# Kernel optimization log

Measured on AMD Instinct MI355X. Metric: run time of the kernel, lower is better.

The kernel has to match this reference:

```python
"""One inference step (DEPTH layers) of a hybrid streaming encoder, run for two request groups that share one set of weights.

Layer (pre-RMSNorm, plain residual adds):
  x <- x + 1/2 * SwiGLU_1(RMSNorm(x))                       macaron half-step FFN
  h  = RMSNorm(x);  P = h @ w_in   (one combined input projection; columns split into
       [B_gate | C_gate | x_in] for the short-conv mixer, [q | k | v] for the
       stick-breaking mixer, [g_A | g_B] per-channel branch gates)
  A  = (B_gate * causal_depthwise_conv3(C_gate * x_in)) @ w_conv_out      (D_MODEL wide)
  Bb = stick_breaking_attention(q, k, v) @ w_attn_out                      (D_MODEL wide)
  x <- x + (sigmoid(g_A) * A + sigmoid(g_B) * Bb) @ w_o                     (one output projection)
  x <- x + 1/2 * SwiGLU_2(RMSNorm(x))
final RMSNorm.

Inputs:
  x_prompt   (BATCH, SEQ, D_MODEL)          first SEQ frames of BATCH new streams, positions 0..SEQ-1
  x_sample   (DEC_BATCH, DEC_SEQ, D_MODEL)  next frames of running streams, positions PAST_LEN..PAST_LEN+DEC_SEQ-1
  cache_k    (DEPTH, DEC_BATCH, PAST_LEN, N_HEADS, HEAD_DIM)   stick-breaking keys of the cached frames
  cache_v    (DEPTH, DEC_BATCH, PAST_LEN, N_HEADS, HEAD_DIM)   stick-breaking values of the cached frames
  state_conv (DEPTH, DEC_BATCH, CONV_W-1, D_CONV)              last 2 conv-input rows (C_gate * x_in)
  layer weights with a leading DEPTH axis; norm_final (D_MODEL,)
Output tuple:
  (y_prompt    (BATCH, SEQ, D_MODEL),
   y_sample    (DEC_BATCH, DEC_SEQ, D_MODEL),
   k_prompt    (DEPTH, BATCH, SEQ, N_HEADS, HEAD_DIM),
   v_prompt    (DEPTH, BATCH, SEQ, N_HEADS, HEAD_DIM),
   conv_prompt (DEPTH, BATCH, CONV_W-1, D_CONV),
   k_sample    (DEPTH, DEC_BATCH, DEC_SEQ, N_HEADS, HEAD_DIM),
   v_sample    (DEPTH, DEC_BATCH, DEC_SEQ, N_HEADS, HEAD_DIM),
   conv_sample (DEPTH, DEC_BATCH, CONV_W-1, D_CONV))
"""
import jax, jax.numpy as jnp
from jax import lax

D_MODEL = 2048
BATCH = 4
SEQ = 2048
DEPTH = 1
DEC_BATCH = 16
DEC_SEQ = 16
PAST_LEN = 2048

N_HEADS = 8
HEAD_DIM = 128
D_ATTN = N_HEADS * HEAD_DIM
D_CONV = 1024
CONV_W = 3
D_FF = 5632
Q_BLOCK = 128
EPS = 1e-6
FFN_SCALE = 0.5
SPLIT_POINTS = (D_CONV, 2 * D_CONV, 3 * D_CONV,
                3 * D_CONV + D_ATTN, 3 * D_CONV + 2 * D_ATTN, 3 * D_CONV + 3 * D_ATTN,
                3 * D_CONV + 3 * D_ATTN + D_MODEL)
D_IN = 3 * D_CONV + 3 * D_ATTN + 2 * D_MODEL


def _rmsnorm(x, g):
    xf = x.astype(jnp.float32)
    y = xf * lax.rsqrt(jnp.mean(xf * xf, axis=-1, keepdims=True) + EPS)
    return (y * g.astype(jnp.float32)).astype(x.dtype)


def _swiglu(x, w_gate_up, w_down):
    gu = jnp.einsum("btd,df->btf", x, w_gate_up)
    g, u = jnp.split(gu, 2, axis=-1)
    return jnp.einsum("btf,fd->btd", jax.nn.silu(g) * u, w_down)


def _causal_conv(u, hist, w):
    T = u.shape[1]
    full = jnp.concatenate([hist.astype(u.dtype), u], axis=1)
    y = full[:, 0:T] * w[0]
    for i in range(1, CONV_W):
        y = y + full[:, i:i + T] * w[i]
    return y, full[:, -(CONV_W - 1):]


def _stick_breaking_block(q, k, v, q_start):
    Tq, Tk = q.shape[1], k.shape[1]
    z = jnp.einsum("bqhd,bkhd->bhqk", q, k,
                   preferred_element_type=jnp.float32) * (HEAD_DIM ** -0.5)
    t_pos = q_start + jnp.arange(Tq)[:, None]
    s_pos = jnp.arange(Tk)[None, :]
    mask = s_pos < t_pos
    sp = jnp.where(mask, jax.nn.softplus(z), 0.0)
    tail = lax.cumsum(sp, axis=3, reverse=True) - sp
    log_a = jnp.where(mask, jax.nn.log_sigmoid(z) - tail, -jnp.inf)
    a = jnp.exp(log_a)
    return jnp.einsum("bhqk,bkhd->bqhd", a.astype(v.dtype), v)


def _stick_breaking(q, k_all, v_all, q_start):
    T = q.shape[1]
    n_blocks = (T + Q_BLOCK - 1) // Q_BLOCK
    outs = []
    for i in range(n_blocks):
        lo, hi = i * Q_BLOCK, min((i + 1) * Q_BLOCK, T)
        end = q_start + hi
        outs.append(_stick_breaking_block(q[:, lo:hi], k_all[:, :end], v_all[:, :end], q_start + lo))
    return jnp.concatenate(outs, axis=1)


def _layer(x, conv_hist, past_k, past_v, q_start,
           g_ffn1, w_gu1, w_dn1, g_mix, w_in, w_conv, w_conv_out, w_attn_out, w_o,
           g_ffn2, w_gu2, w_dn2):
    B, T, _ = x.shape
    x = x + FFN_SCALE * _swiglu(_rmsnorm(x, g_ffn1), w_gu1, w_dn1)
    h = _rmsnorm(x, g_mix)
    proj = jnp.einsum("btd,de->bte", h, w_in)
    cb, cc, cx, q, k, v, ga, gb = jnp.split(proj, SPLIT_POINTS, axis=-1)
    conv_out, new_hist = _causal_conv(cc * cx, conv_hist, w_conv)
    y_a = jnp.einsum("btc,cd->btd", cb * conv_out, w_conv_out)
    q = q.reshape(B, T, N_HEADS, HEAD_DIM)
    k = k.reshape(B, T, N_HEADS, HEAD_DIM)
    v = v.reshape(B, T, N_HEADS, HEAD_DIM)
    if past_k is None:
        k_all, v_all = k, v
    else:
        k_all = jnp.concatenate([past_k.astype(k.dtype), k], axis=1)
        v_all = jnp.concatenate([past_v.astype(v.dtype), v], axis=1)
    o = _stick_breaking(q, k_all, v_all, q_start).reshape(B, T, D_ATTN)
    y_b = jnp.einsum("bte,ed->btd", o, w_attn_out)
    mixed = jax.nn.sigmoid(ga) * y_a + jax.nn.sigmoid(gb) * y_b
    x = x + jnp.einsum("btd,de->bte", mixed, w_o)
    x = x + FFN_SCALE * _swiglu(_rmsnorm(x, g_ffn2), w_gu2, w_dn2)
    return x, new_hist, k, v


def setup_inputs(seed: int = 0) -> dict:
    key = jax.random.key(seed)
    ks = jax.random.split(key, 20)
    f32 = jnp.float32

    def nrm(k, shape, fan_in):
        return jax.random.normal(k, shape, f32) * (fan_in ** -0.5)

    def gain(k, shape):
        return 1.0 + 0.02 * jax.random.normal(k, shape, f32)

    return {
        "x_prompt": jax.random.normal(ks[0], (BATCH, SEQ, D_MODEL), f32),
        "x_sample": jax.random.normal(ks[1], (DEC_BATCH, DEC_SEQ, D_MODEL), f32),
        "cache_k": jax.random.normal(ks[2], (DEPTH, DEC_BATCH, PAST_LEN, N_HEADS, HEAD_DIM), f32),
        "cache_v": jax.random.normal(ks[3], (DEPTH, DEC_BATCH, PAST_LEN, N_HEADS, HEAD_DIM), f32),
        "state_conv": jax.random.normal(ks[4], (DEPTH, DEC_BATCH, CONV_W - 1, D_CONV), f32),
        "norm_ffn1": gain(ks[5], (DEPTH, D_MODEL)),
        "ffn1_w_gate_up": nrm(ks[6], (DEPTH, D_MODEL, 2 * D_FF), D_MODEL),
        "ffn1_w_down": nrm(ks[7], (DEPTH, D_FF, D_MODEL), D_FF),
        "norm_mix": gain(ks[8], (DEPTH, D_MODEL)),
        "w_in": nrm(ks[9], (DEPTH, D_MODEL, D_IN), D_MODEL),
        "conv_w": nrm(ks[10], (DEPTH, CONV_W, D_CONV), CONV_W),
        "w_conv_out": nrm(ks[11], (DEPTH, D_CONV, D_MODEL), D_CONV),
        "w_attn_out": nrm(ks[12], (DEPTH, D_ATTN, D_MODEL), D_ATTN),
        "w_o": nrm(ks[13], (DEPTH, D_MODEL, D_MODEL), D_MODEL),
        "norm_ffn2": gain(ks[14], (DEPTH, D_MODEL)),
        "ffn2_w_gate_up": nrm(ks[15], (DEPTH, D_MODEL, 2 * D_FF), D_MODEL),
        "ffn2_w_down": nrm(ks[16], (DEPTH, D_FF, D_MODEL), D_FF),
        "norm_final": gain(ks[17], (D_MODEL,)),
    }


def reference(x_prompt, x_sample, cache_k, cache_v, state_conv,
              norm_ffn1, ffn1_w_gate_up, ffn1_w_down, norm_mix, w_in, conv_w,
              w_conv_out, w_attn_out, w_o, norm_ffn2, ffn2_w_gate_up, ffn2_w_down,
              norm_final):
    xp, xs = x_prompt, x_sample
    kp_l, vp_l, cp_l, ks_l, vs_l, cs_l = [], [], [], [], [], []
    for l in range(DEPTH):
        w = (norm_ffn1[l], ffn1_w_gate_up[l], ffn1_w_down[l], norm_mix[l], w_in[l], conv_w[l],
             w_conv_out[l], w_attn_out[l], w_o[l], norm_ffn2[l], ffn2_w_gate_up[l], ffn2_w_down[l])
        hist0 = jnp.zeros((xp.shape[0], CONV_W - 1, D_CONV), xp.dtype)
        xp, c_p, k_p, v_p = _layer(xp, hist0, None, None, 0, *w)
        xs, c_s, k_s, v_s = _layer(xs, state_conv[l], cache_k[l], cache_v[l], PAST_LEN, *w)
        kp_l.append(k_p); vp_l.append(v_p); cp_l.append(c_p)
        ks_l.append(k_s); vs_l.append(v_s); cs_l.append(c_s)
    y_prompt = _rmsnorm(xp, norm_final)
    y_sample = _rmsnorm(xs, norm_final)
    k_prompt = jnp.stack(kp_l, axis=0)
    v_prompt = jnp.stack(vp_l, axis=0)
    conv_prompt = jnp.stack(cp_l, axis=0)
    k_sample = jnp.stack(ks_l, axis=0)
    v_sample = jnp.stack(vs_l, axis=0)
    conv_sample = jnp.stack(cs_l, axis=0)
    return (y_prompt, y_sample, k_prompt, v_prompt, conv_prompt, k_sample, v_sample, conv_sample)
```

## Files before the change

### kernel.hip

```cpp
#include <hip/hip_runtime.h>
#include <cstdio>
#include <cstdint>

#ifndef MK_N_LAUNCHES
#define MK_N_LAUNCHES 1
#endif

constexpr int DM = 2048, NB = 4, SEQ = 2048, DECB = 16, DECS = 16, PAST = 2048, NH = 8, HD = 128, DA = 1024, DC = 1024, DFF = 5632, DIN = 10240;
constexpr int MP = NB * SEQ, MS = DECB * DECS, M = MP + MS;
constexpr float EPS = 1e-6f;
constexpr float QSCALE = 0.08838834764831845f * 1.4426950408889634f;
constexpr float SB_THRESH = 160.f;

constexpr size_t O_Y = 0, O_KP = (size_t)M * DM, O_VP = O_KP + (size_t)MP * DA, O_CP = O_VP + (size_t)MP * DA, O_KS = O_CP + (size_t)NB * 2 * DC,
                 O_VS = O_KS + (size_t)MS * DA, O_CS = O_VS + (size_t)MS * DA, O_END = O_CS + (size_t)DECB * 2 * DC;

constexpr size_t MiB = 1u << 20;
constexpr size_t WS_CTL = 0, CTL_ZERO_BYTES = 1 * MiB;
constexpr size_t WS_WGU1 = 2 * MiB, WS_WDN1 = 46 * MiB, WS_WIN = 68 * MiB, WS_WCO = 108 * MiB, WS_WAO = 112 * MiB, WS_WO = 116 * MiB, WS_WGU2 = 124 * MiB, WS_WDN2 = 168 * MiB;
constexpr size_t WS_XN = 190 * MiB, WS_XG = 223 * MiB, WS_ACT = 256 * MiB, WS_T = WS_ACT  , WS_X = 347 * MiB;
constexpr size_t HALF_MIB = MiB / 2;
constexpr size_t WS_CB = 413 * MiB, WS_U = WS_CB + 33 * HALF_MIB, WS_Q = WS_U + 33 * HALF_MIB, WS_K = WS_Q + 33 * HALF_MIB, WS_V = WS_K + 33 * HALF_MIB, WS_O = WS_V + 33 * HALF_MIB;
constexpr size_t WS_SA = 512 * MiB, WS_SB = 545 * MiB, WS_MIXED = 578 * MiB, WS_END = 611 * MiB;
static_assert(WS_O + 33 * HALF_MIB <= WS_SA, "ws map");
static_assert((size_t)M * DFF * 2 <= 91 * MiB && (size_t)M * DM * 4 == 66 * MiB && (size_t)M * DA * 2 == 33 * HALF_MIB, "ws sizes");

constexpr int CW_TMO = 0, CW_CODE = 1, CW_BAR = 4096;

namespace pg8 {
#define PG8_LAS __attribute__((address_space(3)))
typedef unsigned short bf16_t;
typedef short bf16x8 __attribute__((ext_vector_type(8)));
typedef float f32x4 __attribute__((ext_vector_type(4)));
typedef unsigned u32x4 __attribute__((ext_vector_type(4)));
constexpr int BM = 256, BK = 64, HALF = 128, HTB = HALF * BK * 2, STAGE_BYTES = 8 * HTB, NXCD = 8, WGM = 8;

__host__ __device__ __forceinline__ int lds_byte(int r, int c) { const int st = (r >> 4) * 2 + (c >> 5), rr = r & 15, cc = c & 31, ob = rr * 64 + cc * 2; return st * 1024 + (ob ^ (((ob >> 9) & 1) << 5)); }
__host__ __device__ __forceinline__ void stage_rc(int b, int& R, int& C) { const int st = b / 1024, sb = b % 1024, swz = sb ^ (((sb >> 9) & 1) << 5); R = (st >> 1) * 16 + swz / 64; C = (st & 1) * 32 + (swz % 64) / 2; }
__host__ __device__ __forceinline__ int perm32(int rho) { const int n = rho >> 4, i = rho & 15; return 8 * (i >> 2) + 4 * n + (i & 3); }

struct Unit { int pm, pn; };
struct Gemm { const bf16_t* A; const bf16_t* Bt; int M, N, K; };

struct StaticOrder {
    int nM, nN, nwg, G, c;
    __host__ __device__ void init(int M_, int N_, int G_, int c_) { nM = M_ / BM; nN = N_ / BM; nwg = nM * nN; G = G_; c = c_; }
    __host__ __device__ bool next(int i, Unit& u) const {
        const long L = (long)i * G + c; if (L >= nwg) return false;
        int wgid = (int)L; { const int q = nwg / NXCD, r = nwg % NXCD, xcd = wgid % NXCD, off = wgid / NXCD; wgid = (xcd < r ? xcd * (q + 1) : r * (q + 1) + (xcd - r) * q) + off; }
        const int nig = WGM * nN, gid = wgid / nig, fm = gid * WGM, gsz = (nM - fm) < WGM ? (nM - fm) : WGM;
        u.pm = fm + ((wgid % nig) % gsz); u.pn = (wgid % nig) / gsz; return true;
    }
    __device__ __forceinline__ void a_ready(const Unit&) const {}
    __device__ __forceinline__ void done(const Unit&) const {}
};

typedef float f32x2_t __attribute__((ext_vector_type(2))); typedef __bf16 bf16x2_t __attribute__((ext_vector_type(2)));
__device__ __forceinline__ unsigned cvt_pk_bf16(float lo, float hi) { f32x2_t v = {lo, hi}; bf16x2_t b = __builtin_convertvector(v, bf16x2_t); return __builtin_bit_cast(unsigned, b); }
__device__ __forceinline__ u32x4 pack8(const f32x4 a, const f32x4 b) { u32x4 w; w.x = cvt_pk_bf16(a[0], a[1]); w.y = cvt_pk_bf16(a[2], a[3]); w.z = cvt_pk_bf16(b[0], b[1]); w.w = cvt_pk_bf16(b[2], b[3]); return w; }
__device__ __forceinline__ float bf_lo(unsigned w) { return __uint_as_float(w << 16); }
__device__ __forceinline__ float bf_hi(unsigned w) { return __uint_as_float(w & 0xffff0000u); }
__device__ __forceinline__ float sigmoidf_(float x) { return __builtin_amdgcn_rcpf(1.0f + __builtin_amdgcn_exp2f(-1.4426950408889634f * x)); }


struct EpiGU {
    static constexpr bool PERM = true, AFTER_DRAIN = false;
    bf16_t* act;
    __device__ __forceinline__ void operator()(const f32x4 (&acc)[2][2][4][2], const Unit& u, int wr, int wc, int fr, int fq) const {
        const int row0 = u.pm * BM + wr * 64 + fr, f0 = u.pn * HALF + wc * 32 + 8 * fq;
#pragma unroll
        for (int ai = 0; ai < 2; ++ai)
#pragma unroll
            for (int m = 0; m < 4; ++m) {
                f32x4 o[2];
#pragma unroll
                for (int n = 0; n < 2; ++n)
#pragma unroll
                    for (int j = 0; j < 4; ++j) { const float g = acc[ai][0][m][n][j], uu = acc[ai][1][m][n][j]; o[n][j] = g * uu * sigmoidf_(g); }
                *(u32x4*)(act + (size_t)(row0 + ai * HALF + m * 16) * DFF + f0) = pack8(o[0], o[1]);
            }
    }
};
struct EpiDN {
    static constexpr bool PERM = false, AFTER_DRAIN = false;
    const float* res_p; const float* res_s; float* out; float scale;
    __device__ __forceinline__ void operator()(const f32x4 (&acc)[2][2][4][2], const Unit& u, int wr, int wc, int fr, int fq) const {
        const int row0 = u.pm * BM + wr * 64 + fr, col0 = u.pn * BM + wc * 32 + 4 * fq;
        const float* rbase = (u.pm < MP / BM) ? res_p : (res_s - (size_t)MP * DM);
#pragma unroll
        for (int ai = 0; ai < 2; ++ai)
#pragma unroll
            for (int m = 0; m < 4; ++m) { const size_t off = (size_t)(row0 + ai * HALF + m * 16) * DM + col0;
                f32x4 rv[2][2];
#pragma unroll
                for (int bj = 0; bj < 2; ++bj)
#pragma unroll
                    for (int n = 0; n < 2; ++n) rv[bj][n] = *(const f32x4*)(rbase + off + bj * HALF + n * 16);
#pragma unroll
                for (int bj = 0; bj < 2; ++bj)
#pragma unroll
                    for (int n = 0; n < 2; ++n) *(f32x4*)(out + off + bj * HALF + n * 16) = rv[bj][n] + acc[ai][bj][m][n] * scale;
            }
    }
};
struct EpiIN {
    static constexpr bool PERM = true, AFTER_DRAIN = false;
    bf16_t *cb, *uu, *q, *k, *v, *sa, *sb; float* dout;
    __device__ __forceinline__ void operator()(const f32x4 (&acc)[2][2][4][2], const Unit& u, int wr, int wc, int fr, int fq) const {
        const int row0 = u.pm * BM + wr * 64 + fr; const int pn = u.pn; const bool prompt = u.pm < MP / BM;
        if (pn >= 4 && pn < 12) {
            const int c8 = (pn - 4) * HALF + wc * 32 + 8 * fq;
#pragma unroll
            for (int ai = 0; ai < 2; ++ai)
#pragma unroll
                for (int m = 0; m < 4; ++m) { const int row = row0 + ai * HALF + m * 16;
                    const f32x4 o0 = acc[ai][0][m][0] * acc[ai][1][m][0], o1 = acc[ai][0][m][1] * acc[ai][1][m][1];
                    *(u32x4*)(uu + (size_t)row * DC + c8) = pack8(o0, o1);
                    if (fr >= 14) {
                        float* dst = nullptr;
                        if (prompt) { if ((u.pm & 7) == 7 && ai == 1 && wr == 1 && m == 3) dst = dout + O_CP + ((size_t)((u.pm >> 3) * 2 + (fr - 14)) * DC + c8); }
// ... 53 lines not shown
                u32x4 g[2];
#pragma unroll
                for (int bj = 0; bj < 2; ++bj) g[bj] = *(const u32x4*)(sa + off + bj * HALF);
#pragma unroll
                for (int bj = 0; bj < 2; ++bj) { const f32x4 a0 = acc[ai][bj][m][0], a1 = acc[ai][bj][m][1];
                    f32x4 o0, o1; o0[0] = a0[0] * bf_lo(g[bj].x); o0[1] = a0[1] * bf_hi(g[bj].x); o0[2] = a0[2] * bf_lo(g[bj].y); o0[3] = a0[3] * bf_hi(g[bj].y);
                    o1[0] = a1[0] * bf_lo(g[bj].z); o1[1] = a1[1] * bf_hi(g[bj].z); o1[2] = a1[2] * bf_lo(g[bj].w); o1[3] = a1[3] * bf_hi(g[bj].w);
                    *(f32x4*)(t + off + bj * HALF) = o0; *(f32x4*)(t + off + bj * HALF + 4) = o1; } }
    }
};
struct EpiAO {
    static constexpr bool PERM = true, AFTER_DRAIN = false;
    const bf16_t* sb; const float* t; bf16_t* mixed;
    __device__ __forceinline__ void operator()(const f32x4 (&acc)[2][2][4][2], const Unit& u, int wr, int wc, int fr, int fq) const {
        const int row0 = u.pm * BM + wr * 64 + fr, col0 = u.pn * BM + wc * 32 + 8 * fq;
#pragma unroll
        for (int ai = 0; ai < 2; ++ai)
#pragma unroll
            for (int m = 0; m < 4; ++m) { const size_t off = (size_t)(row0 + ai * HALF + m * 16) * DM + col0;
                u32x4 g[2]; f32x4 tv[2][2];
#pragma unroll
                for (int bj = 0; bj < 2; ++bj) { g[bj] = *(const u32x4*)(sb + off + bj * HALF); tv[bj][0] = *(const f32x4*)(t + off + bj * HALF); tv[bj][1] = *(const f32x4*)(t + off + bj * HALF + 4); }
#pragma unroll
                for (int bj = 0; bj < 2; ++bj) { const f32x4 a0 = acc[ai][bj][m][0], a1 = acc[ai][bj][m][1];
                    f32x4 o0, o1; o0[0] = a0[0] * bf_lo(g[bj].x); o0[1] = a0[1] * bf_hi(g[bj].x); o0[2] = a0[2] * bf_lo(g[bj].y); o0[3] = a0[3] * bf_hi(g[bj].y);
                    o1[0] = a1[0] * bf_lo(g[bj].z); o1[1] = a1[1] * bf_hi(g[bj].z); o1[2] = a1[2] * bf_lo(g[bj].w); o1[3] = a1[3] * bf_hi(g[bj].w);
                    *(u32x4*)(mixed + off + bj * HALF) = pack8(o0 + tv[bj][0], o1 + tv[bj][1]); } }
    }
};

template <class Epi, class Sched, bool ALIGN_EPI = false, bool SP2 = false>
__device__ __forceinline__ void gemm_phase(PG8_LAS unsigned char* lds, const Gemm g, const Sched& S, const Epi& E) {
    const int tid = threadIdx.x, wid = __builtin_amdgcn_readfirstlane(tid >> 6), lane = tid & 63, wr = wid >> 2, wc = wid & 3, fr = lane & 15, fq = lane >> 4;
    const int K = g.K, nt = K / BK;
    unsigned voffA[2], voffB[2];
#pragma unroll
    for (int i = 0; i < 2; ++i) { int R, C; stage_rc(tid * 16 + i * 8192, R, C); const int Rb = Epi::PERM ? ((R & ~31) + perm32(R & 31)) : R;
        voffA[i] = (unsigned)(R * K + C) * 2u; voffB[i] = (unsigned)(Rb * K + C) * 2u; }
    const size_t kstep = (size_t)(BK * 2);
    const size_t hstep = (size_t)HALF * K * 2;
    const size_t tstep = 2 * hstep;
    const unsigned ldsw = (unsigned)wid * 1024u;
    const int aoff = lds_byte(wr * 64 + fr, fq * 8), boff = lds_byte(wc * 32 + fr, fq * 8);
#define PG8_SA(b, h) (((b) * 2 + (h)) * HTB)
#define PG8_SB(b, h) ((4 + (b) * 2 + (h)) * HTB)
#define PG8_STAGE(bufoff, gbase, voff) do { _Pragma("unroll") for (int _i = 0; _i < 2; ++_i) \
        __builtin_amdgcn_global_load_lds((const unsigned*)((const char*)(gbase) + (voff)[_i]), (PG8_LAS unsigned*)(lds + (bufoff) + ldsw + _i * 8192), 16, 0, 0); } while (0)
#define PG8_LDA(dst, b, h) do { _Pragma("unroll") for (int m = 0; m < 4; ++m) _Pragma("unroll") for (int k = 0; k < 2; ++k) dst[m][k] = *(const PG8_LAS bf16x8*)(lds + PG8_SA(b, h) + aoff + m * 2048 + k * 1024); } while (0)
#define PG8_LDB(dst, b, h) do { _Pragma("unroll") for (int n = 0; n < 2; ++n) _Pragma("unroll") for (int k = 0; k < 2; ++k) dst[n][k] = *(const PG8_LAS bf16x8*)(lds + PG8_SB(b, h) + boff + n * 2048 + k * 1024); } while (0)
#define PG8_MMA(ai, bj, At, Bt) do { __builtin_amdgcn_s_setprio(1); _Pragma("unroll") for (int m = 0; m < 4; ++m) _Pragma("unroll") for (int n = 0; n < 2; ++n) _Pragma("unroll") for (int k = 0; k < 2; ++k) \
        acc[ai][bj][m][n] = __builtin_amdgcn_mfma_f32_16x16x32_bf16(Bt[n][k], At[m][k], acc[ai][bj][m][n], 0, 0, 0); __builtin_amdgcn_s_setprio(0); } while (0)
#define PG8_WAIT_V(n) asm volatile("s_waitcnt vmcnt(" #n ")" ::: "memory")
#define PG8_WAIT_L(n) asm volatile("s_waitcnt lgkmcnt(" #n ")" ::: "memory")
#define PG8_BAR __builtin_amdgcn_s_barrier()
#define PG8_SCHED __builtin_amdgcn_sched_barrier(0)
    Unit cur, nxt; int ui = 0;
    if (!S.next(0, cur)) return;
    f32x4 acc[2][2][4][2];
#pragma unroll
    for (int a = 0; a < 2; ++a)
#pragma unroll
        for (int b = 0; b < 2; ++b)
#pragma unroll
            for (int m = 0; m < 4; ++m)
#pragma unroll
                for (int n = 0; n < 2; ++n) acc[a][b][m][n] = (f32x4){0.f, 0.f, 0.f, 0.f};
    bf16x8 At[4][2], B0[2][2], B1[2][2];
    const char* cA = (const char*)g.A + (size_t)cur.pm * tstep; const char* cB = (const char*)g.Bt + (size_t)cur.pn * tstep;
    S.a_ready(cur);
    if constexpr (SP2) {
        PG8_STAGE(PG8_SB(0, 0), cB, voffB); PG8_STAGE(PG8_SB(0, 1), cB + hstep, voffB); PG8_STAGE(PG8_SA(0, 0), cA, voffA); PG8_STAGE(PG8_SA(0, 1), cA + hstep, voffA);
        if (wr == 1) PG8_BAR;
        PG8_WAIT_V(2); PG8_BAR;
        PG8_STAGE(PG8_SB(1, 0), cB + kstep, voffB); PG8_STAGE(PG8_SA(1, 0), cA + kstep, voffA); PG8_STAGE(PG8_SB(1, 1), cB + hstep + kstep, voffB);
        PG8_WAIT_V(6); PG8_BAR;
    } else {
        PG8_STAGE(PG8_SB(0, 0), cB, voffB); PG8_STAGE(PG8_SA(0, 0), cA, voffA); PG8_STAGE(PG8_SB(0, 1), cB + hstep, voffB); PG8_STAGE(PG8_SA(0, 1), cA + hstep, voffA);
        if (wr == 1) PG8_BAR;
        PG8_WAIT_V(4); PG8_BAR;
        PG8_STAGE(PG8_SB(1, 0), cB + kstep, voffB); PG8_STAGE(PG8_SA(1, 0), cA + kstep, voffA); PG8_STAGE(PG8_SB(1, 1), cB + hstep + kstep, voffB);
        PG8_WAIT_V(6); PG8_BAR;
    }
    for (;;) {
        const bool has_next = S.next(ui + 1, nxt);
        const char* nA = has_next ? (const char*)g.A + (size_t)nxt.pm * tstep : cA; const char* nB = has_next ? (const char*)g.Bt + (size_t)nxt.pn * tstep : cB;
        for (int t = 0; t < nt; t += 2) {
            const bool last = (t == nt - 2);
            const char* a1 = cA + (size_t)(t + 1) * kstep;
            const char* a2 = last ? nA : cA + (size_t)(t + 2) * kstep; const char* b2 = last ? nB : cB + (size_t)(t + 2) * kstep;
            const char* a3 = a2 + kstep; const char* b3 = b2 + kstep;
            if (last && has_next) S.a_ready(nxt);
            if constexpr (SP2) {
            PG8_LDB(B0, 0, 0); PG8_LDB(B1, 0, 1); PG8_SCHED; PG8_LDA(At, 0, 0); PG8_STAGE(PG8_SA(1, 1), a1 + hstep, voffA);
            PG8_WAIT_V(8); PG8_WAIT_L(0); PG8_BAR; PG8_MMA(0, 0, At, B0); PG8_MMA(0, 1, At, B1); PG8_BAR; PG8_SCHED;
            PG8_LDA(At, 0, 1); PG8_STAGE(PG8_SB(0, 0), b2, voffB); PG8_STAGE(PG8_SB(0, 1), b2 + hstep, voffB); PG8_STAGE(PG8_SA(0, 0), a2, voffA);
            PG8_WAIT_V(8); PG8_WAIT_L(0); PG8_BAR; PG8_MMA(1, 0, At, B0); PG8_MMA(1, 1, At, B1); PG8_BAR; PG8_SCHED;
            PG8_LDB(B0, 1, 0); PG8_LDB(B1, 1, 1); PG8_SCHED; PG8_LDA(At, 1, 0); PG8_STAGE(PG8_SA(0, 1), a2 + hstep, voffA);
            PG8_WAIT_V(8); PG8_WAIT_L(0); PG8_BAR; PG8_MMA(0, 0, At, B0); PG8_MMA(0, 1, At, B1); PG8_BAR; PG8_SCHED;
            PG8_LDA(At, 1, 1); PG8_STAGE(PG8_SB(1, 0), b3, voffB); PG8_STAGE(PG8_SB(1, 1), b3 + hstep, voffB); PG8_STAGE(PG8_SA(1, 0), a3, voffA);
            PG8_WAIT_V(8); PG8_WAIT_L(0); PG8_BAR; PG8_MMA(1, 0, At, B0); PG8_MMA(1, 1, At, B1); PG8_BAR; PG8_SCHED;
            } else {
            PG8_LDB(B0, 0, 0); PG8_SCHED; PG8_LDA(At, 0, 0); PG8_STAGE(PG8_SA(1, 1), a1 + hstep, voffA);
            PG8_WAIT_L(8); PG8_BAR; PG8_WAIT_L(0); PG8_MMA(0, 0, At, B0); PG8_BAR; PG8_SCHED;
            PG8_LDB(B1, 0, 1); PG8_STAGE(PG8_SB(0, 0), b2, voffB);
            PG8_BAR; PG8_WAIT_L(0); PG8_MMA(0, 1, At, B1); PG8_BAR;
            PG8_LDA(At, 0, 1); PG8_STAGE(PG8_SA(0, 0), a2, voffA);
            PG8_BAR; PG8_WAIT_L(0); PG8_MMA(1, 0, At, B0); PG8_BAR; PG8_SCHED;
            PG8_STAGE(PG8_SB(0, 1), b2 + hstep, voffB);
            PG8_WAIT_V(6); PG8_BAR; PG8_MMA(1, 1, At, B1); PG8_BAR;
            PG8_LDB(B0, 1, 0); PG8_SCHED; PG8_LDA(At, 1, 0); PG8_STAGE(PG8_SA(0, 1), a2 + hstep, voffA);
            PG8_WAIT_L(8); PG8_BAR; PG8_WAIT_L(0); PG8_MMA(0, 0, At, B0); PG8_BAR; PG8_SCHED;
            PG8_LDB(B1, 1, 1); PG8_STAGE(PG8_SB(1, 0), b3, voffB);
            PG8_BAR; PG8_WAIT_L(0); PG8_MMA(0, 1, At, B1); PG8_BAR;
            PG8_LDA(At, 1, 1); PG8_STAGE(PG8_SA(1, 0), a3, voffA);
            PG8_BAR; PG8_WAIT_L(0); PG8_MMA(1, 0, At, B0); PG8_BAR; PG8_SCHED;
            PG8_STAGE(PG8_SB(1, 1), b3 + hstep, voffB);
            PG8_WAIT_V(6); PG8_BAR; PG8_MMA(1, 1, At, B1); PG8_BAR;
            }
// ... 320 lines not shown
            xb_add(&bar[XB_XGEN(b.x)], 1u);
            asm volatile("s_waitcnt vmcnt(0)" ::: "memory");
        } else {
            XB_SPIN(xb_ld(&bar[XB_XGEN(b.x)]) == gen, bar);
            __builtin_amdgcn_fence(__ATOMIC_ACQUIRE, "agent");
            asm volatile("s_waitcnt vmcnt(0)" ::: "memory");
        }
    }
    __syncthreads();
}

__device__ __forceinline__ float wave_sum(float v) {
#pragma unroll
    for (int o = 1; o < 64; o <<= 1) v += __shfl_xor(v, o);
    return v;
}
__device__ __forceinline__ int map_row(int mode, int n0) {
    if (mode == 1) { const bool up = n0 >= DFF; const int f = up ? n0 - DFF : n0; return (f >> 7) * 256 + (up ? 128 : 0) + (f & 127); }
    if (mode == 2) { if (n0 >= DC && n0 < 3 * DC) { const bool x = n0 >= 2 * DC; const int c = x ? n0 - 2 * DC : n0 - DC; return DC + (c >> 7) * 256 + (x ? 128 : 0) + (c & 127); } return n0; }
    return n0;
}
__device__ __forceinline__ void p0_transpose_item(const float* W, int K, int N, bf16* WT, int mode, LAS float* scr, int item, int lane) {
    const int nblk = N / 32, kb = item / nblk, nb = item % nblk, k0 = 64 * kb, n0 = 32 * nb; const int orow0 = map_row(mode, n0);
#pragma unroll 8
    for (int i = 0; i < 32; ++i) { const int kk = 2 * i + (lane >> 5); scr[kk * 33 + (lane & 31)] = W[(size_t)(k0 + kk) * N + n0 + (lane & 31)]; }
    LDS_WAIT(); asm volatile("" ::: "memory");
    const int c = lane & 7;
#pragma unroll
    for (int j = 0; j < 4; ++j) { const int n = (lane >> 3) + 8 * j; const LAS float* s = scr + (8 * c) * 33 + n;
        v4u o; o.x = pk2(s[0 * 33], s[1 * 33]); o.y = pk2(s[2 * 33], s[3 * 33]); o.z = pk2(s[4 * 33], s[5 * 33]); o.w = pk2(s[6 * 33], s[7 * 33]);
        *(GAS v4u*)(WT + (size_t)(orow0 + n) * K + k0 + 8 * c) = o; }
    LDS_WAIT(); asm volatile("" ::: "memory");
}
template <bool OUT_F32> __device__ __forceinline__ void rms_row(const float* xrow, const float* g, void* orow, int lane) {
    const f32x4* xr = (const f32x4*)xrow + lane; const f32x4* gr = (const f32x4*)g + lane;
    f32x4 v[8]; float s = 0.f;
#pragma unroll
    for (int j = 0; j < 8; ++j) { v[j] = xr[64 * j]; s += (v[j].x * v[j].x + v[j].y * v[j].y) + (v[j].z * v[j].z + v[j].w * v[j].w); }
    const float rstd = 1.0f / sqrtf(wave_sum(s) * (1.0f / DM) + EPS);
#pragma unroll
    for (int j = 0; j < 8; ++j) { const f32x4 gv = gr[64 * j]; const f32x4 y = v[j] * rstd * gv;
        if (OUT_F32) ((f32x4*)orow + lane)[64 * j] = y;
        else ((unsigned long long*)orow + lane)[64 * j] = (unsigned long long)pk2(y.x, y.y) | ((unsigned long long)pk2(y.z, y.w) << 32); }
}

struct Args { const float* in[18]; float* out; unsigned char* ws; int ph_lo, ph_hi, li, pad; };

__global__ void __launch_bounds__(NWAVES * 64, 2) mk_fwd(Args args) {
    extern __shared__ __attribute__((aligned(16))) unsigned char lds_raw[];
    LAS unsigned char* lds = (LAS unsigned char*)lds_raw;
    volatile LAS unsigned* MISC = (volatile LAS unsigned*)(lds + MISC_OFF);
    const int tid = threadIdx.x, lane = tid & 63, wave = __builtin_amdgcn_readfirstlane(tid >> 6);
    const int G = gridDim.x; const int bx = blockIdx.x; const int vcu = (G % 8 == 0) ? (bx % 8) * (G / 8) + bx / 8 : bx;
#define ws (args.ws)
    gu32* ctl = (gu32*)(ws + WS_CTL);
#define x_prompt (args.in[0])
#define x_sample (args.in[1])
#define cache_k (args.in[2])
#define cache_v (args.in[3])
#define state_conv (args.in[4])
#define g_ffn1 (args.in[5])
#define w_gu1 (args.in[6])
#define w_dn1 (args.in[7])
#define g_mix (args.in[8])
#define w_in (args.in[9])
#define conv_w (args.in[10])
#define w_co (args.in[11])
#define w_ao (args.in[12])
#define w_o (args.in[13])
#define g_ffn2 (args.in[14])
#define w_gu2 (args.in[15])
#define w_dn2 (args.in[16])
#define g_fin (args.in[17])
#define out (args.out)
#define Wgu1 ((bf16*)(ws + WS_WGU1))
#define Wdn1 ((bf16*)(ws + WS_WDN1))
#define Win ((bf16*)(ws + WS_WIN))
#define Wco ((bf16*)(ws + WS_WCO))
#define Wao ((bf16*)(ws + WS_WAO))
#define Wo ((bf16*)(ws + WS_WO))
#define Wgu2 ((bf16*)(ws + WS_WGU2))
#define Wdn2 ((bf16*)(ws + WS_WDN2))
#define XN ((bf16*)(ws + WS_XN))
#define XG ((bf16*)(ws + WS_XG))
#define ACT ((bf16*)(ws + WS_ACT))
#define X ((float*)(ws + WS_X))
#define T ((float*)(ws + WS_T))
#define CB ((bf16*)(ws + WS_CB))
#define U ((bf16*)(ws + WS_U))
#define Qb ((bf16*)(ws + WS_Q))
#define Kb ((bf16*)(ws + WS_K))
#define Vb ((bf16*)(ws + WS_V))
#define Ob ((bf16*)(ws + WS_O))
#define SA ((bf16*)(ws + WS_SA))
#define SBg ((bf16*)(ws + WS_SB))
#define MIXED ((bf16*)(ws + WS_MIXED))
    for (int u = tid; u < (LDS_BYTES - LDSCTL_OFF) / 4; u += NWAVES * 64) ((LAS unsigned*)(lds + LDSCTL_OFF))[u] = 0u;
    __syncthreads();
    XcdBarrier bar; bar.bar = (unsigned*)(ctl + CW_BAR); bar.x = 0; bar.st = nullptr;
    if (N_LAUNCHES == 1) bar = xcd_barrier_post((unsigned*)(ctl + CW_BAR), MISC + 8);
    const int lo = args.ph_lo, hi = args.ph_hi;
#ifndef PH_MASK
#define PH_MASK 0x1fff
#endif
#define IN(k) (((PH_MASK >> (k)) & 1) && lo <= (k) && (k) < hi)
#define SEAM(k) do { if (IN(k) && IN((k) + 1)) xcd_barrier(bar); } while (0)
    const int gw = vcu * NWAVES + wave, NGW = G * NWAVES;

    if (IN(0)) {
        LAS float* scr = (LAS float*)(lds + RING_OFF + wave * 16384);
        constexpr int I_GU = (DM / 64) * (2 * DFF / 32), I_DN = (DFF / 64) * (DM / 32), I_IN = (DM / 64) * (DIN / 32), I_CO = (DC / 64) * (DM / 32), I_AO = (DA / 64) * (DM / 32), I_WO = (DM / 64) * (DM / 32);
        constexpr int NITEMS = 2 * I_GU + 2 * I_DN + I_IN + I_CO + I_AO + I_WO;
        for (int it = gw; it < NITEMS; it += NGW) {
            int r = it;
            if (r < I_GU) { p0_transpose_item(w_gu1, DM, 2 * DFF, Wgu1, 1, scr, r, lane); continue; } r -= I_GU;
            if (r < I_DN) { p0_transpose_item(w_dn1, DFF, DM, Wdn1, 0, scr, r, lane); continue; } r -= I_DN;
            if (r < I_IN) { p0_transpose_item(w_in, DM, DIN, Win, 2, scr, r, lane); continue; } r -= I_IN;
            if (r < I_CO) { p0_transpose_item(w_co, DC, DM, Wco, 0, scr, r, lane); continue; } r -= I_CO;
            if (r < I_AO) { p0_transpose_item(w_ao, DA, DM, Wao, 0, scr, r, lane); continue; } r -= I_AO;
            if (r < I_WO) { p0_transpose_item(w_o, DM, DM, Wo, 0, scr, r, lane); continue; } r -= I_WO;
            if (r < I_GU) { p0_transpose_item(w_gu2, DM, 2 * DFF, Wgu2, 1, scr, r, lane); continue; } r -= I_GU;
            p0_transpose_item(w_dn2, DFF, DM, Wdn2, 0, scr, r, lane);
        }
        for (int m = gw; m < M; m += NGW) { const float* xr = (m < MP) ? x_prompt + (size_t)m * DM : x_sample + (size_t)(m - MP) * DM; rms_row<false>(xr, g_ffn1, XN + (size_t)m * DM, lane); }
    }
    SEAM(0);
    if (IN(1)) { pg8::Gemm g{XN, Wgu1, M, 2 * DFF, DM}; pg8::StaticOrder S; S.init(M, 2 * DFF, G, bx); pg8::EpiGU E{ACT};
        pg8::gemm_phase<pg8::EpiGU, pg8::StaticOrder, true, true>(lds + RING_OFF, g, S, E); }
    SEAM(1);
    if (IN(2)) { pg8::Gemm g{ACT, Wdn1, M, DM, DFF}; pg8::StaticOrder S; S.init(M, DM, G, bx); pg8::EpiDN E{x_prompt, x_sample, X, 0.5f};
        pg8::gemm_phase<pg8::EpiDN, pg8::StaticOrder, true, true>(lds + RING_OFF, g, S, E); }
    SEAM(2);
    if (IN(3)) { for (int m = gw; m < M; m += NGW) rms_row<false>(X + (size_t)m * DM, g_mix, XG + (size_t)m * DM, lane); }
    SEAM(3);
    if (IN(4)) { pg8::Gemm g{XG, Win, M, DIN, DM}; pg8::StaticOrder S; S.init(M, DIN, G, bx); pg8::EpiIN E{CB, U, Qb, Kb, Vb, SA, SBg, out};
        pg8::gemm_phase<pg8::EpiIN, pg8::StaticOrder, true, true>(lds + RING_OFF, g, S, E); }
    SEAM(4);
    if (IN(5)) {
#if !defined(P5_OFF_A)
        for (int u = vcu; u < NB * NH * (SEQ / 256); u += G) { const int bh = u >> 3, qb = u & 7; sba::prompt_unit(bh / NH, bh % NH, qb, Qb, Kb, Vb, Ob, lds + RING_OFF); }
#endif
#if !defined(P5_OFF_B)
        for (int u = vcu; u < DECB * NH; u += G) { const int uu = (u * 2) % (DECB * NH) + (u * 2) / (DECB * NH);
            sba::sample_unit(uu / NH, uu % NH, Qb, Kb, Vb, cache_k, cache_v, Ob, lds + RING_OFF); }
#endif
        for (int it = vcu; it < M / 4; it += G) {
            const int m = 4 * it + (tid >> 7), cg = (tid & 127) * 8;
            const int t = (m < MP) ? (m % SEQ) : ((m - MP) % DECS);
            float u0[8], u1[8], u2[8];
            { const v4u w = *(const v4u*)(U + (size_t)m * DC + cg); u0[0] = pg8::bf_lo(w.x); u0[1] = pg8::bf_hi(w.x); u0[2] = pg8::bf_lo(w.y); u0[3] = pg8::bf_hi(w.y); u0[4] = pg8::bf_lo(w.z); u0[5] = pg8::bf_hi(w.z); u0[6] = pg8::bf_lo(w.w); u0[7] = pg8::bf_hi(w.w); }
            if (t >= 1) { const v4u w = *(const v4u*)(U + (size_t)(m - 1) * DC + cg); u1[0] = pg8::bf_lo(w.x); u1[1] = pg8::bf_hi(w.x); u1[2] = pg8::bf_lo(w.y); u1[3] = pg8::bf_hi(w.y); u1[4] = pg8::bf_lo(w.z); u1[5] = pg8::bf_hi(w.z); u1[6] = pg8::bf_lo(w.w); u1[7] = pg8::bf_hi(w.w); }
            else if (m >= MP) { const float* s = state_conv + ((size_t)((m - MP) / DECS) * 2 + 1) * DC + cg; for (int e = 0; e < 8; ++e) u1[e] = s[e]; }
            else { for (int e = 0; e < 8; ++e) u1[e] = 0.f; }
            if (t >= 2) { const v4u w = *(const v4u*)(U + (size_t)(m - 2) * DC + cg); u2[0] = pg8::bf_lo(w.x); u2[1] = pg8::bf_hi(w.x); u2[2] = pg8::bf_lo(w.y); u2[3] = pg8::bf_hi(w.y); u2[4] = pg8::bf_lo(w.z); u2[5] = pg8::bf_hi(w.z); u2[6] = pg8::bf_lo(w.w); u2[7] = pg8::bf_hi(w.w); }
            else if (m >= MP) { const float* s = state_conv + ((size_t)((m - MP) / DECS) * 2 + t) * DC + cg; for (int e = 0; e < 8; ++e) u2[e] = s[e]; }
            else { for (int e = 0; e < 8; ++e) u2[e] = 0.f; }
            const v4u cw = *(const v4u*)(CB + (size_t)m * DC + cg);
            float c[8]; c[0] = pg8::bf_lo(cw.x); c[1] = pg8::bf_hi(cw.x); c[2] = pg8::bf_lo(cw.y); c[3] = pg8::bf_hi(cw.y); c[4] = pg8::bf_lo(cw.z); c[5] = pg8::bf_hi(cw.z); c[6] = pg8::bf_lo(cw.w); c[7] = pg8::bf_hi(cw.w);
            float r[8];
#pragma unroll
            for (int e = 0; e < 8; ++e) r[e] = c[e] * (conv_w[cg + e] * u2[e] + conv_w[DC + cg + e] * u1[e] + conv_w[2 * DC + cg + e] * u0[e]);
            v4u o; o.x = pk2(r[0], r[1]); o.y = pk2(r[2], r[3]); o.z = pk2(r[4], r[5]); o.w = pk2(r[6], r[7]);
            *(v4u*)(CB + (size_t)m * DC + cg) = o;
        }
    }
    SEAM(5);
    if (IN(6)) { pg8::Gemm g{CB, Wco, M, DM, DC}; pg8::StaticOrder S; S.init(M, DM, G, bx); pg8::EpiCO E{SA, T};
        pg8::gemm_phase<pg8::EpiCO, pg8::StaticOrder, true, true>(lds + RING_OFF, g, S, E); }
    SEAM(6);
    if (IN(7)) { pg8::Gemm g{Ob, Wao, M, DM, DA}; pg8::StaticOrder S; S.init(M, DM, G, bx); pg8::EpiAO E{SBg, T, MIXED};
        pg8::gemm_phase<pg8::EpiAO, pg8::StaticOrder, true, true>(lds + RING_OFF, g, S, E); }
    SEAM(7);
    if (IN(8)) { pg8::Gemm g{MIXED, Wo, M, DM, DM}; pg8::StaticOrder S; S.init(M, DM, G, bx); pg8::EpiDN E{X, X + (size_t)MP * DM, X, 1.0f};
        pg8::gemm_phase<pg8::EpiDN, pg8::StaticOrder, true, true>(lds + RING_OFF, g, S, E); }
    SEAM(8);
    if (IN(9)) { for (int m = gw; m < M; m += NGW) rms_row<false>(X + (size_t)m * DM, g_ffn2, XG + (size_t)m * DM, lane); }
    SEAM(9);
    if (IN(10)) { pg8::Gemm g{XG, Wgu2, M, 2 * DFF, DM}; pg8::StaticOrder S; S.init(M, 2 * DFF, G, bx); pg8::EpiGU E{ACT};
        pg8::gemm_phase<pg8::EpiGU, pg8::StaticOrder, true, true>(lds + RING_OFF, g, S, E); }
    SEAM(10);
    if (IN(11)) { pg8::Gemm g{ACT, Wdn2, M, DM, DFF}; pg8::StaticOrder S; S.init(M, DM, G, bx); pg8::EpiDN E{X, X + (size_t)MP * DM, out + O_Y, 0.5f};
        pg8::gemm_phase<pg8::EpiDN, pg8::StaticOrder, true, true>(lds + RING_OFF, g, S, E); }
    SEAM(11);
    if (IN(12)) { for (int m = gw; m < M; m += NGW) rms_row<true>(out + O_Y + (size_t)m * DM, g_fin, out + O_Y + (size_t)m * DM, lane); }
#undef IN
#undef SEAM
}
#undef x_prompt
#undef x_sample
#undef cache_k
#undef cache_v
#undef state_conv
#undef g_ffn1
#undef w_gu1
#undef w_dn1
#undef g_mix
#undef w_in
#undef conv_w
#undef w_co
#undef w_ao
#undef w_o
#undef g_ffn2
#undef w_gu2
#undef w_dn2
#undef g_fin
#undef out
#undef Wgu1
#undef Wdn1
#undef Win
#undef Wco
#undef Wao
#undef Wo
#undef Wgu2
#undef Wdn2
#undef XN
#undef XG
#undef ACT
#undef X
#undef T
#undef CB
#undef U
#undef Qb
#undef Kb
#undef Vb
#undef Ob
#undef SA
#undef SBg
#undef MIXED
#undef ws

extern "C" void kernel_launch(void* const* d_in, const int* in_sizes, int n_in, void* d_out, int out_size, void* d_ws, size_t ws_size, hipStream_t stream) {
    static int grid = 0;
    if (grid == 0) {
        if (n_in != 18 || in_sizes[0] != MP * DM || (size_t)out_size != O_END || ws_size < WS_END) {
            fprintf(stderr, "kernel_launch: unexpected shapes: n_in %d in0 %d out %d ws %zu (need >= %zu); nothing launched\n", n_in, n_in > 0 ? in_sizes[0] : -1, out_size, ws_size, (size_t)WS_END); grid = -1; return; }
        int dev = 0, cus = 0, per_cu = 0;
        if (hipGetDevice(&dev) != hipSuccess || hipDeviceGetAttribute(&cus, hipDeviceAttributeMultiprocessorCount, dev) != hipSuccess) { grid = -1; return; }
        if (hipFuncSetAttribute((const void*)mk_fwd, hipFuncAttributeMaxDynamicSharedMemorySize, LDS_BYTES) != hipSuccess) { fprintf(stderr, "kernel_launch: hipFuncSetAttribute failed\n"); grid = -1; return; }
        if (hipOccupancyMaxActiveBlocksPerMultiprocessor(&per_cu, (const void*)mk_fwd, NWAVES * 64, LDS_BYTES) != hipSuccess || per_cu < 1) {
            fprintf(stderr, "kernel_launch: occupancy query reports %d workgroups per CU; nothing launched\n", per_cu); (void)hipGetLastError(); grid = -1; return; }
        (void)hipGetLastError();
        grid = cus;
    }
    if (grid < 0) return;
    if (hipMemsetAsync((char*)d_ws + WS_CTL, 0, CTL_ZERO_BYTES, stream) != hipSuccess) return;
    Args a{};
    for (int i = 0; i < 18; ++i) a.in[i] = (const float*)d_in[i];
    a.out = (float*)d_out; a.ws = (unsigned char*)d_ws;
    for (int li = 0; li < N_LAUNCHES; ++li) {
        if (N_LAUNCHES == 1) { a.ph_lo = 0; a.ph_hi = NPHASE; } else { a.ph_lo = li; a.ph_hi = li + 1; }
        a.li = li;
        hipLaunchKernelGGL(mk_fwd, dim3(grid), dim3(NWAVES * 64), LDS_BYTES, stream, a);
    }
}
```

Before: 1.962 ms.

## Split-K the decode-row tile of the FFN down projections and fold reduction into RMSNorm

The single 256-row tile holding the sample (decode) rows in the two FFN down-projection GEMMs is now split along K into 22 slices. Each slice writes fp32 partials to a new workspace buffer. The following RMSNorm phases sum the partials, scale them, add the residual with a workgroup-wide row reduction, and write both the residual stream and the normalized output. This targets the tail imbalance where one long-K tile serialises the end of the phase, at the cost of extra partial-buffer traffic and a larger workspace.

```diff
diff --git a/kernel.hip b/kernel.hip
--- a/kernel.hip
+++ b/kernel.hip
@@ -21,7 +21,7 @@
 constexpr size_t WS_XN = 190 * MiB, WS_XG = 223 * MiB, WS_ACT = 256 * MiB, WS_T = WS_ACT  , WS_X = 347 * MiB;
 constexpr size_t HALF_MIB = MiB / 2;
 constexpr size_t WS_CB = 413 * MiB, WS_U = WS_CB + 33 * HALF_MIB, WS_Q = WS_U + 33 * HALF_MIB, WS_K = WS_Q + 33 * HALF_MIB, WS_V = WS_K + 33 * HALF_MIB, WS_O = WS_V + 33 * HALF_MIB;
-constexpr size_t WS_SA = 512 * MiB, WS_SB = 545 * MiB, WS_MIXED = 578 * MiB, WS_END = 611 * MiB;
+constexpr size_t WS_SA = 512 * MiB, WS_SB = 545 * MiB, WS_MIXED = 578 * MiB, WS_PART = 611 * MiB  , WS_END = 655 * MiB;
 static_assert(WS_O + 33 * HALF_MIB <= WS_SA, "ws map");
 static_assert((size_t)M * DFF * 2 <= 91 * MiB && (size_t)M * DM * 4 == 66 * MiB && (size_t)M * DA * 2 == 33 * HALF_MIB, "ws sizes");
 
@@ -39,17 +39,29 @@
 __host__ __device__ __forceinline__ void stage_rc(int b, int& R, int& C) { const int st = b / 1024, sb = b % 1024, swz = sb ^ (((sb >> 9) & 1) << 5); R = (st >> 1) * 16 + swz / 64; C = (st & 1) * 32 + (swz % 64) / 2; }
 __host__ __device__ __forceinline__ int perm32(int rho) { const int n = rho >> 4, i = rho & 15; return 8 * (i >> 2) + 4 * n + (i & 3); }
 
-struct Unit { int pm, pn; };
+struct Unit { int pm, pn, ks, k0, nt; };
 struct Gemm { const bf16_t* A; const bf16_t* Bt; int M, N, K; };
 
 struct StaticOrder {
-    int nM, nN, nwg, G, c;
-    __host__ __device__ void init(int M_, int N_, int G_, int c_) { nM = M_ / BM; nN = N_ / BM; nwg = nM * nN; G = G_; c = c_; }
+    int nM, nN, nwg, G, c, knt;
+    __host__ __device__ void init(int M_, int N_, int G_, int c_, int K_) { nM = M_ / BM; nN = N_ / BM; nwg = nM * nN; G = G_; c = c_; knt = K_ / BK; }
     __host__ __device__ bool next(int i, Unit& u) const {
         const long L = (long)i * G + c; if (L >= nwg) return false;
         int wgid = (int)L; { const int q = nwg / NXCD, r = nwg % NXCD, xcd = wgid % NXCD, off = wgid / NXCD; wgid = (xcd < r ? xcd * (q + 1) : r * (q + 1) + (xcd - r) * q) + off; }
         const int nig = WGM * nN, gid = wgid / nig, fm = gid * WGM, gsz = (nM - fm) < WGM ? (nM - fm) : WGM;
-        u.pm = fm + ((wgid % nig) % gsz); u.pn = (wgid % nig) / gsz; return true;
+        u.pm = fm + ((wgid % nig) % gsz); u.pn = (wgid % nig) / gsz; u.ks = -1; u.k0 = 0; u.nt = knt; return true;
+    }
+    __device__ __forceinline__ void a_ready(const Unit&) const {}
+    __device__ __forceinline__ void done(const Unit&) const {}
+};
+struct SkOrder {
+    StaticOrder base; int nslice, slice_nt, npiece;
+    __host__ __device__ void init(int G_, int c_, int K_, int slice_nt_) { base.init(MP, DM, G_, c_, K_); slice_nt = slice_nt_; nslice = (K_ / BK) / slice_nt_; npiece = nslice * (DM / BM); }
+    __host__ __device__ bool next(int i, Unit& u) const {
+        const long L = (long)i * base.G + base.c;
+        if (L < base.nwg) return base.next(i, u);
+        const int p = (int)(L - base.nwg); if (p >= npiece) return false;
+        u.pm = MP / BM; u.pn = p % (DM / BM); u.ks = p / (DM / BM); u.k0 = u.ks * slice_nt * BK; u.nt = slice_nt; return true;
     }
     __device__ __forceinline__ void a_ready(const Unit&) const {}
     __device__ __forceinline__ void done(const Unit&) const {}
@@ -83,9 +95,21 @@
 };
 struct EpiDN {
     static constexpr bool PERM = false, AFTER_DRAIN = false;
-    const float* res_p; const float* res_s; float* out; float scale;
+    const float* res_p; const float* res_s; float* out; float scale; float* part;
     __device__ __forceinline__ void operator()(const f32x4 (&acc)[2][2][4][2], const Unit& u, int wr, int wc, int fr, int fq) const {
         const int row0 = u.pm * BM + wr * 64 + fr, col0 = u.pn * BM + wc * 32 + 4 * fq;
+        if (u.ks >= 0) {
+            float* pb = part + ((size_t)u.ks * BM + wr * 64 + fr) * DM + col0;
+#pragma unroll
+            for (int ai = 0; ai < 2; ++ai)
+#pragma unroll
+                for (int m = 0; m < 4; ++m)
+#pragma unroll
+                    for (int bj = 0; bj < 2; ++bj)
+#pragma unroll
+                        for (int n = 0; n < 2; ++n) *(f32x4*)(pb + (size_t)(ai * HALF + m * 16) * DM + bj * HALF + n * 16) = acc[ai][bj][m][n];
+            return;
+        }
         const float* rbase = (u.pm < MP / BM) ? res_p : (res_s - (size_t)MP * DM);
 #pragma unroll
         for (int ai = 0; ai < 2; ++ai)
@@ -205,7 +229,7 @@
 template <class Epi, class Sched, bool ALIGN_EPI = false, bool SP2 = false>
 __device__ __forceinline__ void gemm_phase(PG8_LAS unsigned char* lds, const Gemm g, const Sched& S, const Epi& E) {
     const int tid = threadIdx.x, wid = __builtin_amdgcn_readfirstlane(tid >> 6), lane = tid & 63, wr = wid >> 2, wc = wid & 3, fr = lane & 15, fq = lane >> 4;
-    const int K = g.K, nt = K / BK;
+    const int K = g.K;
     unsigned voffA[2], voffB[2];
 #pragma unroll
     for (int i = 0; i < 2; ++i) { int R, C; stage_rc(tid * 16 + i * 8192, R, C); const int Rb = Epi::PERM ? ((R & ~31) + perm32(R & 31)) : R;
@@ -239,7 +263,7 @@
 #pragma unroll
                 for (int n = 0; n < 2; ++n) acc[a][b][m][n] = (f32x4){0.f, 0.f, 0.f, 0.f};
     bf16x8 At[4][2], B0[2][2], B1[2][2];
-    const char* cA = (const char*)g.A + (size_t)cur.pm * tstep; const char* cB = (const char*)g.Bt + (size_t)cur.pn * tstep;
+    const char* cA = (const char*)g.A + (size_t)cur.pm * tstep + (size_t)cur.k0 * 2; const char* cB = (const char*)g.Bt + (size_t)cur.pn * tstep + (size_t)cur.k0 * 2;
     S.a_ready(cur);
     if constexpr (SP2) {
         PG8_STAGE(PG8_SB(0, 0), cB, voffB); PG8_STAGE(PG8_SB(0, 1), cB + hstep, voffB); PG8_STAGE(PG8_SA(0, 0), cA, voffA); PG8_STAGE(PG8_SA(0, 1), cA + hstep, voffA);
@@ -256,7 +280,8 @@
     }
     for (;;) {
         const bool has_next = S.next(ui + 1, nxt);
-        const char* nA = has_next ? (const char*)g.A + (size_t)nxt.pm * tstep : cA; const char* nB = has_next ? (const char*)g.Bt + (size_t)nxt.pn * tstep : cB;
+        const char* nA = has_next ? (const char*)g.A + (size_t)nxt.pm * tstep + (size_t)nxt.k0 * 2 : cA; const char* nB = has_next ? (const char*)g.Bt + (size_t)nxt.pn * tstep + (size_t)nxt.k0 * 2 : cB;
+        const int nt = cur.nt;
         for (int t = 0; t < nt; t += 2) {
             const bool last = (t == nt - 2);
             const char* a1 = cA + (size_t)(t + 1) * kstep;
@@ -643,16 +668,40 @@
         *(GAS v4u*)(WT + (size_t)(orow0 + n) * K + k0 + 8 * c) = o; }
     LDS_WAIT(); asm volatile("" ::: "memory");
 }
-template <bool OUT_F32> __device__ __forceinline__ void rms_row(const float* xrow, const float* g, void* orow, int lane) {
+template <bool OUT_F32, int NSL> __device__ __forceinline__ void rms_row(const float* xrow, const float* g, void* orow, int lane, const float* prow = nullptr, float pscale = 0.f, float* xout = nullptr) {
     const f32x4* xr = (const f32x4*)xrow + lane; const f32x4* gr = (const f32x4*)g + lane;
     f32x4 v[8]; float s = 0.f;
 #pragma unroll
-    for (int j = 0; j < 8; ++j) { v[j] = xr[64 * j]; s += (v[j].x * v[j].x + v[j].y * v[j].y) + (v[j].z * v[j].z + v[j].w * v[j].w); }
+    for (int j = 0; j < 8; ++j) { v[j] = xr[64 * j];
+        if (NSL > 0) { f32x4 a = {0.f, 0.f, 0.f, 0.f};
+#pragma unroll 2
+            for (int sl = 0; sl < NSL; ++sl) a += ((const f32x4*)(prow + (size_t)sl * 256 * DM) + lane)[64 * j];
+            v[j] += a * pscale; if (xout) ((f32x4*)xout + lane)[64 * j] = v[j]; }
+        s += (v[j].x * v[j].x + v[j].y * v[j].y) + (v[j].z * v[j].z + v[j].w * v[j].w); }
     const float rstd = 1.0f / sqrtf(wave_sum(s) * (1.0f / DM) + EPS);
 #pragma unroll
     for (int j = 0; j < 8; ++j) { const f32x4 gv = gr[64 * j]; const f32x4 y = v[j] * rstd * gv;
         if (OUT_F32) ((f32x4*)orow + lane)[64 * j] = y;
         else ((unsigned long long*)orow + lane)[64 * j] = (unsigned long long)pk2(y.x, y.y) | ((unsigned long long)pk2(y.z, y.w) << 32); }
+}
+
+template <bool OUT_F32, int NSL> __device__ __forceinline__ void rms_row_wg(const float* xrow, const float* g, void* orow, int lane, int wave, const float* prow, float pscale, float* xout, LAS float* red) {
+    const int c4 = wave * 64 + lane;
+    f32x4 v = ((const f32x4*)xrow)[c4]; f32x4 a = {0.f, 0.f, 0.f, 0.f};
+#pragma unroll
+    for (int sl = 0; sl < NSL; ++sl) a += ((const f32x4*)(prow + (size_t)sl * 256 * DM))[c4];
+    v += a * pscale; if (xout) ((f32x4*)xout)[c4] = v;
+    const float ss = wave_sum((v.x * v.x + v.y * v.y) + (v.z * v.z + v.w * v.w));
+    if (lane == 0) red[wave] = ss;
+    __syncthreads();
+    float tot = 0.f;
+#pragma unroll
+    for (int w = 0; w < 8; ++w) tot += red[w];
+    const float rstd = 1.0f / sqrtf(tot * (1.0f / DM) + EPS);
+    const f32x4 gv = ((const f32x4*)g)[c4]; const f32x4 y = v * rstd * gv;
+    if (OUT_F32) ((f32x4*)orow)[c4] = y;
+    else ((unsigned long long*)orow)[c4] = (unsigned long long)pk2(y.x, y.y) | ((unsigned long long)pk2(y.z, y.w) << 32);
+    __syncthreads();
 }
 
 struct Args { const float* in[18]; float* out; unsigned char* ws; int ph_lo, ph_hi, li, pad; };
@@ -706,6 +755,7 @@
 #define SA ((bf16*)(ws + WS_SA))
 #define SBg ((bf16*)(ws + WS_SB))
 #define MIXED ((bf16*)(ws + WS_MIXED))
+#define PART ((float*)(ws + WS_PART))
     for (int u = tid; u < (LDS_BYTES - LDSCTL_OFF) / 4; u += NWAVES * 64) ((LAS unsigned*)(lds + LDSCTL_OFF))[u] = 0u;
     __syncthreads();
     XcdBarrier bar; bar.bar = (unsigned*)(ctl + CW_BAR); bar.x = 0; bar.st = nullptr;
@@ -733,18 +783,21 @@
             if (r < I_GU) { p0_transpose_item(w_gu2, DM, 2 * DFF, Wgu2, 1, scr, r, lane); continue; } r -= I_GU;
             p0_transpose_item(w_dn2, DFF, DM, Wdn2, 0, scr, r, lane);
         }
-        for (int m = gw; m < M; m += NGW) { const float* xr = (m < MP) ? x_prompt + (size_t)m * DM : x_sample + (size_t)(m - MP) * DM; rms_row<false>(xr, g_ffn1, XN + (size_t)m * DM, lane); }
+        for (int m = gw; m < M; m += NGW) { const float* xr = (m < MP) ? x_prompt + (size_t)m * DM : x_sample + (size_t)(m - MP) * DM; rms_row<false, 0>(xr, g_ffn1, XN + (size_t)m * DM, lane); }
     }
     SEAM(0);
-    if (IN(1)) { pg8::Gemm g{XN, Wgu1, M, 2 * DFF, DM}; pg8::StaticOrder S; S.init(M, 2 * DFF, G, bx); pg8::EpiGU E{ACT};
+    if (IN(1)) { pg8::Gemm g{XN, Wgu1, M, 2 * DFF, DM}; pg8::StaticOrder S; S.init(M, 2 * DFF, G, bx, DM); pg8::EpiGU E{ACT};
         pg8::gemm_phase<pg8::EpiGU, pg8::StaticOrder, true, true>(lds + RING_OFF, g, S, E); }
     SEAM(1);
-    if (IN(2)) { pg8::Gemm g{ACT, Wdn1, M, DM, DFF}; pg8::StaticOrder S; S.init(M, DM, G, bx); pg8::EpiDN E{x_prompt, x_sample, X, 0.5f};
-        pg8::gemm_phase<pg8::EpiDN, pg8::StaticOrder, true, true>(lds + RING_OFF, g, S, E); }
+    if (IN(2)) { pg8::Gemm g{ACT, Wdn1, M, DM, DFF}; pg8::SkOrder S; S.init(G, bx, DFF, 4); pg8::EpiDN E{x_prompt, x_sample, X, 0.5f, PART};
+        pg8::gemm_phase<pg8::EpiDN, pg8::SkOrder, true, true>(lds + RING_OFF, g, S, E); }
     SEAM(2);
-    if (IN(3)) { for (int m = gw; m < M; m += NGW) rms_row<false>(X + (size_t)m * DM, g_mix, XG + (size_t)m * DM, lane); }
+    if (IN(3)) {
+        for (int r = vcu; r < MS; r += G) rms_row_wg<false, 22>(x_sample + (size_t)r * DM, g_mix, XG + (size_t)(MP + r) * DM, lane, wave, PART + (size_t)r * DM, 0.5f, X + (size_t)(MP + r) * DM, (LAS float*)(lds + LDSCTL_OFF + 4096));
+        for (int m = gw; m < MP; m += NGW) rms_row<false, 0>(X + (size_t)m * DM, g_mix, XG + (size_t)m * DM, lane);
+    }
     SEAM(3);
-    if (IN(4)) { pg8::Gemm g{XG, Win, M, DIN, DM}; pg8::StaticOrder S; S.init(M, DIN, G, bx); pg8::EpiIN E{CB, U, Qb, Kb, Vb, SA, SBg, out};
+    if (IN(4)) { pg8::Gemm g{XG, Win, M, DIN, DM}; pg8::StaticOrder S; S.init(M, DIN, G, bx, DM); pg8::EpiIN E{CB, U, Qb, Kb, Vb, SA, SBg, out};
         pg8::gemm_phase<pg8::EpiIN, pg8::StaticOrder, true, true>(lds + RING_OFF, g, S, E); }
     SEAM(4);
     if (IN(5)) {
@@ -776,24 +829,27 @@
         }
     }
     SEAM(5);
-    if (IN(6)) { pg8::Gemm g{CB, Wco, M, DM, DC}; pg8::StaticOrder S; S.init(M, DM, G, bx); pg8::EpiCO E{SA, T};
+    if (IN(6)) { pg8::Gemm g{CB, Wco, M, DM, DC}; pg8::StaticOrder S; S.init(M, DM, G, bx, DC); pg8::EpiCO E{SA, T};
         pg8::gemm_phase<pg8::EpiCO, pg8::StaticOrder, true, true>(lds + RING_OFF, g, S, E); }
     SEAM(6);
-    if (IN(7)) { pg8::Gemm g{Ob, Wao, M, DM, DA}; pg8::StaticOrder S; S.init(M, DM, G, bx); pg8::EpiAO E{SBg, T, MIXED};
+    if (IN(7)) { pg8::Gemm g{Ob, Wao, M, DM, DA}; pg8::StaticOrder S; S.init(M, DM, G, bx, DA); pg8::EpiAO E{SBg, T, MIXED};
         pg8::gemm_phase<pg8::EpiAO, pg8::StaticOrder, true, true>(lds + RING_OFF, g, S, E); }
     SEAM(7);
-    if (IN(8)) { pg8::Gemm g{MIXED, Wo, M, DM, DM}; pg8::StaticOrder S; S.init(M, DM, G, bx); pg8::EpiDN E{X, X + (size_t)MP * DM, X, 1.0f};
+    if (IN(8)) { pg8::Gemm g{MIXED, Wo, M, DM, DM}; pg8::StaticOrder S; S.init(M, DM, G, bx, DM); pg8::EpiDN E{X, X + (size_t)MP * DM, X, 1.0f, nullptr};
         pg8::gemm_phase<pg8::EpiDN, pg8::StaticOrder, true, true>(lds + RING_OFF, g, S, E); }
     SEAM(8);
-    if (IN(9)) { for (int m = gw; m < M; m += NGW) rms_row<false>(X + (size_t)m * DM, g_ffn2, XG + (size_t)m * DM, lane); }
+    if (IN(9)) { for (int m = gw; m < M; m += NGW) rms_row<false, 0>(X + (size_t)m * DM, g_ffn2, XG + (size_t)m * DM, lane); }
     SEAM(9);
-    if (IN(10)) { pg8::Gemm g{XG, Wgu2, M, 2 * DFF, DM}; pg8::StaticOrder S; S.init(M, 2 * DFF, G, bx); pg8::EpiGU E{ACT};
+    if (IN(10)) { pg8::Gemm g{XG, Wgu2, M, 2 * DFF, DM}; pg8::StaticOrder S; S.init(M, 2 * DFF, G, bx, DM); pg8::EpiGU E{ACT};
         pg8::gemm_phase<pg8::EpiGU, pg8::StaticOrder, true, true>(lds + RING_OFF, g, S, E); }
     SEAM(10);
-    if (IN(11)) { pg8::Gemm g{ACT, Wdn2, M, DM, DFF}; pg8::StaticOrder S; S.init(M, DM, G, bx); pg8::EpiDN E{X, X + (size_t)MP * DM, out + O_Y, 0.5f};
-        pg8::gemm_phase<pg8::EpiDN, pg8::StaticOrder, true, true>(lds + RING_OFF, g, S, E); }
+    if (IN(11)) { pg8::Gemm g{ACT, Wdn2, M, DM, DFF}; pg8::SkOrder S; S.init(G, bx, DFF, 4); pg8::EpiDN E{X, X + (size_t)MP * DM, out + O_Y, 0.5f, PART};
+        pg8::gemm_phase<pg8::EpiDN, pg8::SkOrder, true, true>(lds + RING_OFF, g, S, E); }
     SEAM(11);
-    if (IN(12)) { for (int m = gw; m < M; m += NGW) rms_row<true>(out + O_Y + (size_t)m * DM, g_fin, out + O_Y + (size_t)m * DM, lane); }
+    if (IN(12)) {
+        for (int r = vcu; r < MS; r += G) rms_row_wg<true, 22>(X + (size_t)(MP + r) * DM, g_fin, out + O_Y + (size_t)(MP + r) * DM, lane, wave, PART + (size_t)r * DM, 0.5f, nullptr, (LAS float*)(lds + LDSCTL_OFF + 4096));
+        for (int m = gw; m < MP; m += NGW) rms_row<true, 0>(out + O_Y + (size_t)m * DM, g_fin, out + O_Y + (size_t)m * DM, lane);
+    }
 #undef IN
 #undef SEAM
 }
@@ -838,6 +894,7 @@
 #undef SA
 #undef SBg
 #undef MIXED
+#undef PART
 #undef ws
 
 extern "C" void kernel_launch(void* const* d_in, const int* in_sizes, int n_in, void* d_out, int out_size, void* d_ws, size_t ws_size, hipStream_t stream) {
```

Measured after the change: 1.791 ms. 8.7% less time.
